# Kernel optimization log

Hardware: AMD Instinct MI355X
Metric: run time of the kernel (lower is better)

Reference implementation:

```python
import math
import jax, jax.numpy as jnp
from jax import lax
import numpy as np

D_MODEL = 1024
BATCH = 8
SEQ = 4096
DEPTH = 4

N_MIXERS = 3
REL_BUCKETS = 32
REL_EXACT = REL_BUCKETS // 2
REL_MAX_DIST = 128
ATTN_HEADS = 16
HEAD_DIM = D_MODEL // ATTN_HEADS
NSA_KV_HEADS = 4
NSA_QPG = ATTN_HEADS // NSA_KV_HEADS
CMP_STRIDE = 16
CMP_LEN = 2 * CMP_STRIDE
CMP_HIDDEN = 2 * HEAD_DIM
SEL_BLOCK = 64
SEL_COUNT = 16
NSA_WINDOW = 512
NSA_QBLOCK = 64
NSA_IN = ATTN_HEADS * HEAD_DIM + 6 * NSA_KV_HEADS * HEAD_DIM + 3 * ATTN_HEADS
HGRN_HEADS = 8
HGRN_KDIM = D_MODEL // HGRN_HEADS
HGRN_VDIM = D_MODEL // HGRN_HEADS
HGRN_CHUNK = 64
SWA_KV_HEADS = 2
SWA_QPG = ATTN_HEADS // SWA_KV_HEADS
SWA_WINDOW = 128
SWA_BLOCK = SWA_WINDOW
SWA_IN = ATTN_HEADS * HEAD_DIM + 2 * SWA_KV_HEADS * HEAD_DIM
D_FF = 2816
LN_EPS = 1e-5
RMS_EPS = 1e-6
NEG_INF = -1e30
N_NSA = len(range(0, DEPTH, N_MIXERS))
N_HGRN = len(range(1, DEPTH, N_MIXERS))
N_SWA = len(range(2, DEPTH, N_MIXERS))


F32 = jnp.float32


def _layer_norm(x, g, b):
    xf = x.astype(F32)
    mu = jnp.mean(xf, axis=-1, keepdims=True)
    xc = xf - mu
    var = jnp.mean(xc * xc, axis=-1, keepdims=True)
    return (xc * lax.rsqrt(var + LN_EPS) * g.astype(F32) + b.astype(F32)).astype(x.dtype)


def _swiglu(x, w_gate, w_up, w_down):
    return (jax.nn.silu(x @ w_gate) * (x @ w_up)) @ w_down


def _t5_bucket(dist):
    n = jnp.maximum(dist, 0)
    nf = jnp.maximum(n, 1).astype(F32)
    large = REL_EXACT + (jnp.log(nf / REL_EXACT) / math.log(REL_MAX_DIST / REL_EXACT)
                         * (REL_BUCKETS - REL_EXACT)).astype(jnp.int32)
    return jnp.where(n < REL_EXACT, n, jnp.minimum(large, REL_BUCKETS - 1))


def _rel_bias(table, dist):
    return jnp.moveaxis(table[_t5_bucket(dist)], -1, 0).astype(F32)


def _masked_softmax(logits, valid):
    p = jax.nn.softmax(jnp.where(valid, logits.astype(F32), NEG_INF), axis=-1)
    return jnp.where(valid, p, 0.0)


def _lower_bounds(lb_param):
    sm = jax.nn.softmax(lb_param.astype(F32), axis=0)
    return jnp.cumsum(sm, axis=0) - sm[0]


def _nsa(x, w_in, w_out, cmp_pos, cmp_w1, cmp_w2, rel_bias):
    B, T, _ = x.shape
    dt = x.dtype
    G, Q, Dh = NSA_KV_HEADS, NSA_QPG, HEAD_DIM
    n_cmp = T // CMP_STRIDE - 1
    n_blk = T // SEL_BLOCK
    n_sel = min(SEL_COUNT, n_blk)
    n_qb = T // NSA_QBLOCK
    scale = Dh ** -0.5
    kvw = G * Dh
    h = x @ w_in
    sizes = [ATTN_HEADS * Dh] + [kvw] * 6
    q, k_c, v_c, k_s, v_s, k_w, v_w, gate = jnp.split(h, np.cumsum(sizes).tolist(), axis=-1)

    def heads(z):
        return z.reshape(B, T, G, Dh)

    def compress(z, pos, w1, w2):
        ch = heads(z).reshape(B, T // CMP_STRIDE, CMP_STRIDE, G, Dh)
        blk = jnp.concatenate([ch[:, :-1], ch[:, 1:]], axis=2) + pos[:, None, :]
        hid = jax.nn.gelu(jnp.einsum('bnlgd,lde->bnge', blk, w1))
        return jnp.einsum('bnge,ed->bgnd', hid, w2)

    kc = compress(k_c, cmp_pos[0], cmp_w1[0], cmp_w2[0])
    vc = compress(v_c, cmp_pos[1], cmp_w1[1], cmp_w2[1])
    cmp_end = CMP_STRIDE * jnp.arange(n_cmp, dtype=jnp.int32) + CMP_LEN - 1
    ci = np.arange(n_cmp)[:, None]
    bj = np.arange(n_blk)[None, :]
    overlap = jnp.asarray(((CMP_STRIDE * ci < SEL_BLOCK * (bj + 1)) &
                           (CMP_STRIDE * ci + CMP_LEN > SEL_BLOCK * bj)).astype(np.float32))

    def sel_blocks(z):
        return heads(z).reshape(B, n_blk, SEL_BLOCK, G, Dh).transpose(0, 3, 1, 2, 4)

    ks, vs = sel_blocks(k_s), sel_blocks(v_s)

    def win_keys(z):
        return jnp.pad(heads(z).transpose(0, 2, 1, 3), ((0, 0), (0, 0), (NSA_WINDOW, 0), (0, 0)))

    kw, vw = win_keys(k_w), win_keys(v_w)
    q_blocks = q.reshape(B, n_qb, NSA_QBLOCK, G, Q, Dh).transpose(1, 0, 3, 4, 2, 5)
    g_blocks = jax.nn.sigmoid(gate.astype(F32)).reshape(B, n_qb, NSA_QBLOCK, G, Q, 3).transpose(1, 0, 3, 4, 2, 5)
    bi = jnp.arange(B)[:, None, None, None]
    gi = jnp.arange(G)[None, :, None, None]
    tab_g = rel_bias.reshape(REL_BUCKETS, G, Q).transpose(1, 0, 2)
    blk_ids = jnp.arange(n_blk, dtype=jnp.int32)
    tok_in_blk = jnp.arange(SEL_BLOCK, dtype=jnp.int32)
    win_off = jnp.arange(NSA_WINDOW + NSA_QBLOCK, dtype=jnp.int32)

    def block(args):
        qb, gb, qi = args
        t = qi * NSA_QBLOCK + jnp.arange(NSA_QBLOCK, dtype=jnp.int32)
        d_c = t[:, None] - cmp_end[None, :]
        l_c = (jnp.einsum('bgqtd,bgnd->bgqtn', qb, kc).astype(F32) * scale
               + _rel_bias(rel_bias, d_c).reshape(G, Q, NSA_QBLOCK, n_cmp))
        p_c = _masked_softmax(l_c, d_c >= 0)
        o_c = jnp.einsum('bgqtn,bgnd->bgqtd', p_c.astype(dt), vc)
        imp = jnp.einsum('bgqtn,nj->bgtj', p_c, overlap)
        cur = (t // SEL_BLOCK)[:, None]
        forced = (blk_ids == 0) | (blk_ids == cur) | (blk_ids == cur - 1)
        imp = jnp.where(blk_ids > cur, -1e9, jnp.where(forced, 1e9, imp))
        _, idx = lax.top_k(imp, n_sel)
        k_g = ks[bi, gi, idx].reshape(B, G, NSA_QBLOCK, n_sel * SEL_BLOCK, Dh)
        v_g = vs[bi, gi, idx].reshape(B, G, NSA_QBLOCK, n_sel * SEL_BLOCK, Dh)
        pos = (idx[..., None] * SEL_BLOCK + tok_in_blk).reshape(B, G, NSA_QBLOCK, n_sel * SEL_BLOCK)
        d_s = t[:, None] - pos
        b_s = tab_g[gi, _t5_bucket(d_s)].transpose(0, 1, 4, 2, 3).astype(F32)
        l_s = jnp.einsum('bgqtd,bgtsd->bgqts', qb, k_g).astype(F32) * scale + b_s
        p_s = _masked_softmax(l_s, (d_s >= 0)[:, :, None])
        o_s = jnp.einsum('bgqts,bgtsd->bgqtd', p_s.astype(dt), v_g)
        start = qi * NSA_QBLOCK
        k_wb = lax.dynamic_slice_in_dim(kw, start, NSA_WINDOW + NSA_QBLOCK, axis=2)
        v_wb = lax.dynamic_slice_in_dim(vw, start, NSA_WINDOW + NSA_QBLOCK, axis=2)
        s_abs = start - NSA_WINDOW + win_off
        d_w = t[:, None] - s_abs[None, :]
        valid_w = (d_w >= 0) & (d_w < NSA_WINDOW) & (s_abs >= 0)[None, :]
        l_w = (jnp.einsum('bgqtd,bgsd->bgqts', qb, k_wb).astype(F32) * scale
               + _rel_bias(rel_bias, d_w).reshape(G, Q, NSA_QBLOCK, NSA_WINDOW + NSA_QBLOCK))
        p_w = _masked_softmax(l_w, valid_w)
        o_w = jnp.einsum('bgqts,bgsd->bgqtd', p_w.astype(dt), v_wb)
        return (gb[..., 0:1] * o_c + gb[..., 1:2] * o_s + gb[..., 2:3] * o_w).astype(dt)

    o = lax.map(block, (q_blocks, g_blocks, jnp.arange(n_qb, dtype=jnp.int32)))
    o = o.transpose(1, 0, 4, 2, 3, 5).reshape(B, T, D_MODEL)
    return o @ w_out


def _hgrn2(x, w_in, w_out, norm_gain, lb):
    B, T, _ = x.shape
    H, K, V, C = HGRN_HEADS, HGRN_KDIM, HGRN_VDIM, HGRN_CHUNK
    n_ch = T // C
    h = (x @ w_in).astype(F32)
    zq, zf, zi, zg = jnp.split(h, 4, axis=-1)
    lbf = lb.astype(F32)
    q = jax.nn.silu(zq)
    log_f = jnp.logaddexp(jnp.log(lbf), jnp.log1p(-lbf) + jax.nn.log_sigmoid(zf))
    k = (1.0 - lbf) * jax.nn.sigmoid(-zf)

    def chunks(z, d):
        return z.reshape(B, n_ch, C, H, d).transpose(1, 0, 3, 2, 4)

    causal = jnp.tril(jnp.ones((C, C), dtype=bool))[None, None, :, :, None]

    def step(S, inp):
        qc, kc, vc, gc = inp
        bcum = jnp.cumsum(gc, axis=2)
        o_inter = jnp.einsum('bhck,bhkv->bhcv', qc * jnp.exp(bcum), S)
        diff = jnp.where(causal, bcum[:, :, :, None, :] - bcum[:, :, None, :, :], -jnp.inf)
        a = jnp.einsum('bhtk,bhsk,bhtsk->bhts', qc, kc, jnp.exp(diff))
        o_intra = jnp.einsum('bhts,bhsv->bhtv', a, vc)
        b_last = bcum[:, :, -1]
        S_new = (jnp.exp(b_last)[..., None] * S
                 + jnp.einsum('bhsk,bhsv->bhkv', kc * jnp.exp(b_last[:, :, None] - bcum), vc))
        return S_new, o_inter + o_intra

    S0 = jnp.zeros((B, H, K, V), F32)
    _, o = lax.scan(step, S0, (chunks(q, K), chunks(k, K), chunks(zi, V), chunks(log_f, K)))
    o = o.transpose(1, 0, 3, 2, 4).reshape(B, T, H, V)
    o = o * lax.rsqrt(jnp.mean(o * o, axis=-1, keepdims=True) + RMS_EPS) * norm_gain.astype(F32)
    o = o * jax.nn.silu(zg.reshape(B, T, H, V))
    return o.reshape(B, T, D_MODEL).astype(x.dtype) @ w_out


def _swa(x, w_in, w_out, sinks, rel_bias):
    B, T, _ = x.shape
    nb = T // SWA_BLOCK
    Kv, Q, Dh, L = SWA_KV_HEADS, SWA_QPG, HEAD_DIM, SWA_BLOCK
    scale = Dh ** -0.5
    h = x @ w_in
    q, k, v = jnp.split(h, [ATTN_HEADS * Dh, ATTN_HEADS * Dh + Kv * Dh], axis=-1)
    q = q.reshape(B, nb, L, Kv, Q, Dh)

    def band(z):
        z = jnp.pad(z.reshape(B, T, Kv, Dh), ((0, 0), (L, 0), (0, 0), (0, 0))).reshape(B, nb + 1, L, Kv, Dh)
        return jnp.concatenate([z[:, :-1], z[:, 1:]], axis=2)

    kb, vb = band(k), band(v)
    tl = jnp.arange(L, dtype=jnp.int32)
    sl = jnp.arange(2 * L, dtype=jnp.int32)
    dist = tl[:, None] + L - sl[None, :]
    bias = _rel_bias(rel_bias, dist).reshape(Kv, Q, L, 2 * L)
    abs_s = jnp.arange(nb, dtype=jnp.int32)[:, None] * L - L + sl[None, :]
    valid = ((dist >= 0) & (dist < SWA_WINDOW))[None] & (abs_s >= 0)[:, None, :]
    logits = jnp.einsum('bntgqd,bnsgd->bngqts', q, kb).astype(F32) * scale + bias
    logits = jnp.where(valid[None, :, None, None], logits, NEG_INF)
    sink = sinks.astype(F32).reshape(Kv, Q)[None, None, :, :, None, None]
    m = jnp.maximum(jnp.max(logits, axis=-1, keepdims=True), sink)
    e = jnp.exp(logits - m)
    p = e / (jnp.sum(e, axis=-1, keepdims=True) + jnp.exp(sink - m))
    o = jnp.einsum('bngqts,bnsgd->bntgqd', p.astype(x.dtype), vb).reshape(B, T, D_MODEL)
    return o @ w_out


def setup_inputs(seed: int = 0) -> dict:
    key = jax.random.key(seed)
    ks = jax.random.split(key, 22)
    beta = (8.0 * DEPTH) ** -0.25
    D = D_MODEL

    def nrm(k, shape, scale):
        return jax.random.normal(k, shape, F32) * scale

# ... rest of the reference not shown
```

## Files before the change

kernel.hip:

```cpp
#include <hip/hip_runtime.h>
#include <hip/hip_cooperative_groups.h>
#include <cstdio>
namespace cg = cooperative_groups;

typedef unsigned short bf16_t;
typedef short bf16x8 __attribute__((ext_vector_type(8)));
typedef short s16x4 __attribute__((ext_vector_type(4)));
typedef float f32x4 __attribute__((ext_vector_type(4)));
typedef float f32x16 __attribute__((ext_vector_type(16)));
typedef unsigned u32x2 __attribute__((ext_vector_type(2)));
typedef unsigned u32x4 __attribute__((ext_vector_type(4)));
#define LAS __attribute__((address_space(3)))
#define DI __device__ __forceinline__

constexpr int MTOK = 32768, DM = 1024, DFF = 2816, SEQ = 4096, NB = 8;
constexpr float ALPHA = 1.681792830507429f;
constexpr size_t MiB = 1ull << 20;
constexpr size_t W_GU1 = 0, W_D1 = 11534336, W_GU2 = 17301504, W_D2 = 28835840, W_IN = 34603008, W_OUT = 42991616,
                 W_W1T = 45088768, W_W2T = 46137344, W_C = 46170112;
constexpr size_t C_GU1 = W_C, C_GU2 = C_GU1 + 2 * 5632 * 4, C_IN = C_GU2 + 2 * 5632 * 4, C_POSB = C_IN + 2 * 4096 * 4,
                 C_LBV = C_POSB + 2 * 256 * 4, C_BTAB = C_LBV + 1024 * 4, C_END = C_BTAB + 16 * 132 * 4;
constexpr size_t WS_TB = 48 * MiB, WS_BIG = 112 * MiB, WS_O = 432 * MiB, WS_MISC = 496 * MiB;
constexpr size_t WS_DSTATS = WS_MISC, WS_STATS = WS_DSTATS + 262144, WS_SUMSQ = WS_STATS + 3 * MiB, WS_KC = WS_SUMSQ + 1 * MiB, WS_VC = WS_KC + 1 * MiB, WS_BAR = WS_VC + 1 * MiB,
                 WS_G13 = WS_BAR + 16384, WS_B13 = WS_G13 + 13 * 4096, WS_END = WS_B13 + 13 * 4096;
static_assert(C_END <= 48 * MiB, "weights region");
constexpr int LDS_BYTES = 144 * 1024;

struct P {
  const float *x, *rel_bias, *ln_gain, *ln_bias, *f1g, *f1u, *f1d, *f2g, *f2u, *f2d, *nsa_win, *nsa_wout, *nsa_pos, *nsa_w1, *nsa_w2,
      *hg_win, *hg_wout, *hg_gain, *hg_lb, *swa_win, *swa_wout, *swa_sinks;
  float* out; unsigned char* ws;
  int rep_nsa, rep_conv, rep_cmp, rep_misc, rep_down, rep_hg, rep_epi, rep_pad;
};

DI unsigned pk2(float a, float b) { typedef __bf16 bf2 __attribute__((ext_vector_type(2))); bf2 v; v[0] = (__bf16)a; v[1] = (__bf16)b; return __builtin_bit_cast(unsigned, v); }
DI bf16_t f2bf(float a) { return __builtin_bit_cast(unsigned short, (__bf16)a); }
DI float bf2f(bf16_t v) { return __uint_as_float(((unsigned)v) << 16); }
DI int lane_id_() { int l; asm volatile("v_mbcnt_lo_u32_b32 %0, -1, 0\n\tv_mbcnt_hi_u32_b32 %0, -1, %0" : "=v"(l)); return l; }
DI float sigmoidf_(float v) { return __builtin_amdgcn_rcpf(1.0f + __builtin_amdgcn_exp2f(-1.4426950408889634f * v)); }


#define XB_TMO      128
#define XB_XCNT(j)  (256  + 64 * (j))
#define XB_XSUB(j)  (1280 + 64 * (j))
#define XB_XGEN(j)  (2304 + 64 * (j))
#define XB_TOP      3328
#define XB_TOPGEN   3392
#define XCD_BAR_WORDS 3456
#define XB_SPIN_CAP (1u << 20)
DI unsigned xb_ld(unsigned* p)              { return __hip_atomic_load(p, __ATOMIC_RELAXED, __HIP_MEMORY_SCOPE_AGENT); }
DI unsigned xb_add(unsigned* p, unsigned v) { return __hip_atomic_fetch_add(p, v, __ATOMIC_RELAXED, __HIP_MEMORY_SCOPE_AGENT); }
DI unsigned xb_xcc_id() { return (unsigned)__builtin_amdgcn_s_getreg((3 << 11) | 20) & 0xFu; }
#define XB_SPIN(cond, bar) do { unsigned _sp = 0; while (cond) { __builtin_amdgcn_s_sleep(1); \
    if ((++_sp & 255u) == 0u) { if (xb_ld(&(bar)[XB_TMO])) break; if (_sp > XB_SPIN_CAP) { atomicAdd(&(bar)[XB_TMO], 1u); break; } } } } while (0)
struct XcdBarrier { unsigned* bar; unsigned x; volatile LAS unsigned* st; };
DI XcdBarrier xcd_barrier_post(int wv, unsigned* bar, volatile LAS unsigned* st) {
  XcdBarrier b; b.bar = bar; b.x = xb_xcc_id(); b.st = st;
  if (wv == 0 && lane_id_() == 0) (void)xb_add(&bar[XB_XCNT(b.x)], 1u);
  return b;
}
DI void xcd_barrier_complete(unsigned* bar, unsigned x, unsigned& nloc, unsigned& nx) {
  const unsigned G = gridDim.x * gridDim.y * gridDim.z;
  unsigned sum, cnt, mine, sp = 0u;
  for (;;) {
    sum = 0u; cnt = 0u; mine = 0u;
#pragma unroll 1
    for (unsigned j = 0; j < 16; ++j) { const unsigned c = xb_ld(&bar[XB_XCNT(j)]); sum += c; cnt += (c > 0u) ? 1u : 0u; mine = (j == x) ? c : mine; }
    if (sum == G) break;
    __builtin_amdgcn_s_sleep(1);
    if ((++sp & 255u) == 0u) { if (xb_ld(&bar[XB_TMO])) break; if (sp > XB_SPIN_CAP) { atomicAdd(&bar[XB_TMO], 1u); break; } }
  }
  nloc = mine > 0u ? mine : 1u; nx = cnt > 0u ? cnt : 1u;
}
DI void xcd_barrier(int wv, const XcdBarrier& b) {
  asm volatile("s_waitcnt vmcnt(0)" ::: "memory");
  __syncthreads();
  if (wv == 0 && lane_id_() == 0) {
    unsigned* bar = b.bar;
    __builtin_amdgcn_s_waitcnt(0);
    unsigned nloc = b.st[0], nx = b.st[1];
    if (nloc == 0u) { xcd_barrier_complete(bar, b.x, nloc, nx); b.st[0] = nloc; b.st[1] = nx; }
    const unsigned old = xb_add(&bar[XB_XSUB(b.x)], 1u);
    const unsigned gen = old / nloc;
    if (old + 1u == (gen + 1u) * nloc) {
      __builtin_amdgcn_fence(__ATOMIC_RELEASE, "agent");
      asm volatile("s_waitcnt vmcnt(0)" ::: "memory");
      const unsigned og = xb_add(&bar[XB_TOP], 1u);
      const unsigned tg = og / nx;
      if (og + 1u == (tg + 1u) * nx) xb_add(&bar[XB_TOPGEN], 1u);
      else XB_SPIN(xb_ld(&bar[XB_TOPGEN]) == tg, bar);
      __builtin_amdgcn_fence(__ATOMIC_ACQUIRE, "agent");
// ... 184 lines not shown
};
struct EpiIn {
  int mode; bf16_t* h; int ld; const float* stats; const float* c1; const float* c2; const float* lbv;
  bf16_t *hq, *hk, *hv, *hg; _Float16* hlf; int reps;
  template <int SECT>
  DI void body(const f32x4 (&acc)[2][2][4][2], const pg8::Unit& u, int wr, int wc, int fr, int fq) const {
    const int col0 = u.pn * 256 + wc * 32 + 8 * fq;
#pragma unroll
    for (int ai = 0; ai < 2; ++ai)
#pragma unroll
      for (int m = 0; m < 4; ++m) {
        const int row = u.pm * 256 + ai * 128 + wr * 64 + m * 16 + fr; float a, bb, mu, rstd; row_affine(stats, row, a, bb, mu, rstd);
#pragma unroll
        for (int bj = 0; bj < 2; ++bj) {
          const int col = col0 + bj * 128;
          f32x4 v[2];
#pragma unroll
          for (int n = 0; n < 2; ++n) v[n] = acc[ai][bj][m][n] * a + (*(const f32x4*)(c1 + col + 4 * n)) * bb + *(const f32x4*)(c2 + col + 4 * n);
          if (SECT < 0) { u32x4 w; w[0] = pk2(v[0][0], v[0][1]); w[1] = pk2(v[0][2], v[0][3]); w[2] = pk2(v[1][0], v[1][1]); w[3] = pk2(v[1][2], v[1][3]); *(u32x4*)(h + (size_t)row * ld + col) = w; }
          else {
            const int cc = col & 1023; const size_t off = (size_t)row * 1024 + cc;
            if (SECT == 0 || SECT == 3) { u32x4 w;
#pragma unroll
              for (int n = 0; n < 2; ++n) { w[2 * n] = pk2(v[n][0] * sigmoidf_(v[n][0]), v[n][1] * sigmoidf_(v[n][1])); w[2 * n + 1] = pk2(v[n][2] * sigmoidf_(v[n][2]), v[n][3] * sigmoidf_(v[n][3])); }
              *(u32x4*)((SECT == 0 ? hq : hg) + off) = w; }
            else if (SECT == 1) {
              typedef _Float16 h8 __attribute__((ext_vector_type(8))); h8 lf; u32x4 w;
#pragma unroll
              for (int n = 0; n < 2; ++n) { const f32x4 lb = *(const f32x4*)(lbv + cc + 4 * n); float kk[4];
#pragma unroll
                for (int j = 0; j < 4; ++j) { kk[j] = (1.0f - lb[j]) * __builtin_amdgcn_rcpf(1.0f + __builtin_amdgcn_exp2f(1.4426950408889634f * v[n][j])); lf[4 * n + j] = (_Float16)__logf(1.0f - kk[j]); }
                w[2 * n] = pk2(kk[0], kk[1]); w[2 * n + 1] = pk2(kk[2], kk[3]); }
              *(u32x4*)(hk + off) = w; *(h8*)(hlf + off) = lf;
            }
            else { u32x4 w; w[0] = pk2(v[0][0], v[0][1]); w[1] = pk2(v[0][2], v[0][3]); w[2] = pk2(v[1][0], v[1][1]); w[3] = pk2(v[1][2], v[1][3]); *(u32x4*)(hv + off) = w; }
          }
        }
        asm volatile("" ::: "memory");
      }
  }
  DI void operator()(const f32x4 (&acc)[2][2][4][2], const pg8::Unit& u, int wr, int wc, int fr, int fq) const {
    if (mode == 0) body<-1>(acc, u, wr, wc, fr, fq);
    else { const int sect = u.pn >> 2;
      if (sect == 0) body<0>(acc, u, wr, wc, fr, fq); else if (sect == 1) body<1>(acc, u, wr, wc, fr, fq); else if (sect == 2) body<2>(acc, u, wr, wc, fr, fq); else body<3>(acc, u, wr, wc, fr, fq); }
  }
};

DI void conv_strip(int wv, LAS unsigned char* lds, const float* src, int ldn, int K, int n0, int nvalid, bf16_t* dst, int dstrow0, const float* g, const float* b, float* c1, float* c2, bool perm = true) {
  LAS bf16_t* tile = (LAS bf16_t*)lds;
  LAS float* red = (LAS float*)(lds + 64 * 72 * 2);
  int tid_ = wv * 64 + lane_id_(); asm volatile("" : "+v"(tid_)); const int tid = tid_, kr = tid >> 4, nc = (tid & 15) * 4;
  const bool colok = (n0 + nc) < nvalid;
  float s1[4] = {0.f, 0.f, 0.f, 0.f}, s2[4] = {0.f, 0.f, 0.f, 0.f};
  for (int k0 = 0; k0 < K; k0 += 64) {
    f32x4 w[2];
#pragma unroll
    for (int rr = 0; rr < 2; ++rr) { const int k = k0 + kr + rr * 32; w[rr] = colok ? *(const f32x4*)(src + (size_t)k * ldn + n0 + nc) : (f32x4){0.f, 0.f, 0.f, 0.f}; }
    __syncthreads();
#pragma unroll
    for (int rr = 0; rr < 2; ++rr) { const int k = k0 + kr + rr * 32; const float gk = g ? g[k] : 1.0f, bk = b ? b[k] : 0.0f;
#pragma unroll
      for (int j = 0; j < 4; ++j) { const bf16_t v = f2bf(w[rr][j] * gk); tile[(nc + j) * 72 + kr + rr * 32] = v; s1[j] += bf2f(v); s2[j] += bk * w[rr][j]; } }
    __syncthreads();
    { const int n = tid >> 3, kc = (tid & 7) * 8; const int cc = n & 31, slot = (n & 32) + (perm ? 16 * ((cc >> 2) & 1) + 4 * (cc >> 3) + (cc & 3) : cc);
      *(u32x4*)(dst + (size_t)(dstrow0 + slot) * K + k0 + kc) = *(const LAS u32x4*)(tile + n * 72 + kc); }
  }
  if (c1) {
    __syncthreads();
#pragma unroll
    for (int j = 0; j < 4; ++j) { red[kr * 64 + nc + j] = s1[j]; red[2048 + kr * 64 + nc + j] = s2[j]; }
    __syncthreads();
    if (tid < 128) { const int n = tid & 63, which = tid >> 6; float s = 0.f; for (int i = 0; i < 32; ++i) s += red[which * 2048 + i * 64 + n]; (which ? c2 : c1)[dstrow0 + n] = s; }
  }
  __syncthreads();
}

DI void convert_phase(int wv, const P& p_, int L, LAS unsigned char* lds) {
  P p = p_; { size_t z_ = 0; asm volatile("" : "+s"(z_)); p.ws = p_.ws + z_; }
  const int kind = L % 3, slot = L / 3;
  const int nin = kind == 0 ? 44 : (kind == 1 ? 64 : 20);
  const int njobs = 208 + nin + 16 + (kind == 0 ? 6 : 0);
  unsigned char* ws = p.ws;
  for (int j = blockIdx.x; j < njobs; j += gridDim.x) {
    if (j < 208) {
      const int f = j / 104, jj = j % 104;
      const float* lg = p.ln_gain + (size_t)(L * 3 + (f == 0 ? -1 : 1)) * DM; const float* lbias = p.ln_bias + (size_t)(L * 3 + (f == 0 ? -1 : 1)) * DM;
      const bool fold = !(L == 0 && f == 0);
      float* cbase = (float*)(ws + (f == 0 ? C_GU1 : C_GU2));
      if (jj < 88) {
        const int up = jj / 44, s = jj % 44, n0 = s * 64;
        const float* src = (f == 0 ? (up ? p.f1u : p.f1g) : (up ? p.f2u : p.f2g)) + (size_t)L * DM * DFF;
        conv_strip(wv, lds, src, DFF, DM, n0, DFF, (bf16_t*)(ws + (f == 0 ? W_GU1 : W_GU2)), (n0 >> 7) * 256 + (n0 & 127) + up * 128, fold ? lg : nullptr, fold ? lbias : nullptr, cbase, cbase + 5632);
      } else {
        const int s = jj - 88;
        const float* src = (f == 0 ? p.f1d : p.f2d) + (size_t)L * DFF * DM;
        conv_strip(wv, lds, src, DM, DFF, s * 64, DM, (bf16_t*)(ws + (f == 0 ? W_D1 : W_D2)), s * 64, nullptr, nullptr, nullptr, nullptr);
      }
    } else if (j < 208 + nin) {
      const int s = j - 208; const float* lg = p.ln_gain + (size_t)(L * 3) * DM; const float* lbias = p.ln_bias + (size_t)(L * 3) * DM;
      const float* src = kind == 0 ? p.nsa_win + (size_t)slot * DM * 2608 : (kind == 1 ? p.hg_win + (size_t)slot * DM * 4096 : p.swa_win + (size_t)slot * DM * 1280);
      const int ldn = kind == 0 ? 2608 : (kind == 1 ? 4096 : 1280);
      float* cbase = (float*)(ws + C_IN);
      conv_strip(wv, lds, src, ldn, DM, s * 64, ldn, (bf16_t*)(ws + W_IN), s * 64, lg, lbias, cbase, cbase + 4096);
    } else if (j < 208 + nin + 16) {
      const int s = j - 208 - nin;
      const float* src = kind == 0 ? p.nsa_wout + (size_t)slot * DM * DM : (kind == 1 ? p.hg_wout + (size_t)slot * DM * DM : p.swa_wout + (size_t)slot * DM * DM);
      conv_strip(wv, lds, src, DM, DM, s * 64, DM, (bf16_t*)(ws + W_OUT), s * 64, nullptr, nullptr, nullptr, nullptr);
    } else {
      const int s = j - 208 - nin - 16;
      if (s < 4) { const int kv = s >> 1, st = s & 1; float* pb = (float*)(ws + C_POSB) + kv * 256;
        conv_strip(wv, lds, p.nsa_w1 + ((size_t)slot * 2 + kv) * 2048 * 128, 128, 2048, st * 64, 128, (bf16_t*)(ws + W_W1T) + (size_t)kv * 128 * 2048, st * 64, nullptr, p.nsa_pos + ((size_t)slot * 2 + kv) * 2048, pb + 128, pb, false); }
      else { const int kv = s - 4; conv_strip(wv, lds, p.nsa_w2 + ((size_t)slot * 2 + kv) * 128 * 64, 64, 128, 0, 64, (bf16_t*)(ws + W_W2T) + (size_t)kv * 64 * 128, 0, nullptr, nullptr, nullptr, nullptr, false); }
    }
  }
}

DI void init_phase(int wv, const P& p_) {
  P p = p_; { size_t z_ = 0; asm volatile("" : "+s"(z_)); p.ws = p_.ws + z_; }
  int tid_ = wv * 64 + lane_id_(); asm volatile("" : "+v"(tid_)); const size_t gtid = (size_t)blockIdx.x * 512 + tid_, gsz = (size_t)gridDim.x * 512;
  for (size_t i = gtid; i < (4 * MiB) / 16; i += gsz) ((f32x4*)(p.ws + WS_STATS))[i] = (f32x4){0.f, 0.f, 0.f, 0.f};
  for (size_t i = gtid; i < (size_t)MTOK; i += gsz) { ((float*)(p.ws + WS_DSTATS))[2 * i] = 0.f; ((float*)(p.ws + WS_DSTATS))[2 * i + 1] = 1024.0f * (1.0f - 1e-5f); }
  if (gtid < 13 * 1024) { ((float*)(p.ws + WS_G13))[gtid] = gtid < 1024 ? 1.0f : p.ln_gain[gtid - 1024]; ((float*)(p.ws + WS_B13))[gtid] = gtid < 1024 ? 0.0f : p.ln_bias[gtid - 1024]; }
  for (size_t i = gtid; i < (size_t)MTOK * DM / 4; i += gsz) { const f32x4 v = ((const f32x4*)p.x)[i]; u32x2 w; w.x = pk2(v[0], v[1]); w.y = pk2(v[2], v[3]); ((u32x2*)(p.ws + WS_TB))[i] = w; }
  if (gtid < 16 * 132) { const int hd = (int)gtid / 132, d = (int)gtid % 132; int bk;
    if (d < 16) bk = d; else { const float v = logf((float)d / 16.0f) / 2.0794415416798357f * 16.0f; bk = 16 + (int)v; if (bk > 31 || d >= 128) bk = 31; }
    ((float*)(p.ws + C_BTAB))[gtid] = p.rel_bias[bk * 16 + hd]; }
  if (gtid < 1024) { const float a0 = p.hg_lb[gtid], a1 = p.hg_lb[1024 + gtid], a2 = p.hg_lb[2048 + gtid], a3 = p.hg_lb[3072 + gtid];
    const float mx = fmaxf(fmaxf(a0, a1), fmaxf(a2, a3)); const float e0 = expf(a0 - mx), e1 = expf(a1 - mx), e2 = expf(a2 - mx), e3 = expf(a3 - mx);
    ((float*)(p.ws + C_LBV))[gtid] = e1 / (e0 + e1 + e2 + e3); }
}

DI void final_ln(int wv, const P& p_, const float* stats, const float* g, const float* b) {
  P p = p_; { size_t z_ = 0; asm volatile("" : "+s"(z_)); p.ws = p_.ws + z_; }
  int tid_ = wv * 64 + lane_id_(); asm volatile("" : "+v"(tid_)); const size_t gtid = (size_t)blockIdx.x * 512 + tid_, gsz = (size_t)gridDim.x * 512;
  for (size_t i = gtid; i < (size_t)MTOK * DM / 4; i += gsz) {
    const int row = (int)(i >> 8), c = (int)(i & 255) * 4; float a, bb, mu, rstd; row_affine(stats, row, a, bb, mu, rstd);
    const f32x4 v = ((const f32x4*)p.out)[i]; ((f32x4*)p.out)[i] = (v - mu) * rstd * (*(const f32x4*)(g + c)) + *(const f32x4*)(b + c);
  }
}
#define MFMA32(a, b, c) __builtin_amdgcn_mfma_f32_32x32x16_bf16((a), (b), (c), 0, 0, 0)
#define MFMA16(a, b, c) __builtin_amdgcn_mfma_f32_16x16x32_bf16((a), (b), (c), 0, 0, 0)
DI int crow(int reg, int h) { return (reg & 3) + 8 * (reg >> 2) + 4 * h; }
constexpr int KS_STRIDE = 72;

struct KVRegs { u32x4 k; bf16x8 v; };
DI void kv_load(KVRegs& r, const bf16_t* kg, const bf16_t* vg, size_t ldg, int tid) {
  asm volatile("" : "+v"(tid));
  const int key = tid >> 3, d8 = (tid & 7) * 8;
  r.k = *(const u32x4*)(kg + (size_t)key * ldg + d8); r.v = *(const bf16x8*)(vg + (size_t)key * ldg + d8);
}
DI void kv_store(const KVRegs& r, LAS bf16_t* Ks, LAS bf16_t* Vt, int vstride, int vcol0, int tid) {
  asm volatile("" : "+v"(tid));
  const int key = tid >> 3, d8 = (tid & 7) * 8;
  *(LAS u32x4*)(Ks + key * KS_STRIDE + d8) = r.k;
#pragma unroll
  for (int i = 0; i < 8; ++i) Vt[(d8 + i) * vstride + vcol0 + key] = (bf16_t)r.v[i];
}
DI void attn_scores(const LAS bf16_t* Ks, const bf16x8 (&qf)[4], int r, int h, f32x16 (&s)[2]) {
#pragma unroll
  for (int sub = 0; sub < 2; ++sub) {
    f32x16 a;
#pragma unroll
    for (int i = 0; i < 16; ++i) a[i] = 0.f;
#pragma unroll
    for (int ks = 0; ks < 4; ++ks) { const bf16x8 kf = *(const LAS bf16x8*)(Ks + (sub * 32 + r) * KS_STRIDE + ks * 16 + 8 * h); a = MFMA32(kf, qf[ks], a); }
    s[sub] = a;
  }
}
constexpr float QK_SCALE2 = 0.125f * 1.4426950408889634f;
DI void attn_logits(f32x16 (&s)[2], int t, int tw, int nt, int h, int base, int stride, int dmax, bool ok, const LAS float* btl) {
  const int dmin = tw - (base + 63 * stride), dmaxw = tw + nt - 1 - base;
  const bool far = dmin >= 128, interior = dmin >= 0 && dmaxw < dmax;
  const float bfar = btl[128];
  if (far && interior) {
#pragma unroll
    for (int sub = 0; sub < 2; ++sub)
#pragma unroll
      for (int reg = 0; reg < 16; ++reg) s[sub][reg] = ok ? s[sub][reg] * QK_SCALE2 + bfar : -1e30f;
  } else if (far) {
#pragma unroll
    for (int sub = 0; sub < 2; ++sub)
#pragma unroll
      for (int reg = 0; reg < 16; ++reg) {
        const int kk = sub * 32 + crow(reg, h); const int d = t - (base + kk * stride);
        const bool valid = (d >= 0) && (d < dmax) && ok;
        s[sub][reg] = valid ? s[sub][reg] * QK_SCALE2 + bfar : -1e30f;
      }
  } else {
#pragma unroll
    for (int sub = 0; sub < 2; ++sub)
#pragma unroll
      for (int reg = 0; reg < 16; ++reg) {
        const int kk = sub * 32 + crow(reg, h); const int d = t - (base + kk * stride);
        const bool valid = (d >= 0) && (d < dmax) && ok;
        const int di = d < 0 ? 0 : (d > 128 ? 128 : d);
        const float bsv = btl[di];
        const float x = s[sub][reg] * QK_SCALE2 + bsv;
        s[sub][reg] = valid ? x : -1e30f;
      }
  }
}
DI void attn_pv(const LAS bf16_t* Vt, int vstride, const f32x16 (&p)[2], f32x16 (&O)[2], int r, int h) {
#pragma unroll
  for (int sub = 0; sub < 2; ++sub)
#pragma unroll
    for (int s2 = 0; s2 < 2; ++s2) {
      u32x4 pp;
#pragma unroll
      for (int j = 0; j < 4; ++j) pp[j] = pk2(p[sub][8 * s2 + 2 * j], p[sub][8 * s2 + 2 * j + 1]);
      const bf16x8 pf = __builtin_bit_cast(bf16x8, pp);
#pragma unroll
      for (int dt = 0; dt < 2; ++dt) {
        const LAS bf16_t* vp = Vt + (dt * 32 + r) * vstride + sub * 32 + 16 * s2 + 4 * h;
        const s16x4 lo = *(const LAS s16x4*)vp, hi = *(const LAS s16x4*)(vp + 8);
        const bf16x8 vf = __builtin_shufflevector(lo, hi, 0, 1, 2, 3, 4, 5, 6, 7);
        O[dt] = MFMA32(vf, pf, O[dt]);
      }
    }
}
template <bool WITH_O>
DI void attn_online(f32x16 (&s)[2], float& m, float& l, f32x16 (&O)[2]) {
  float mx = -1e30f;
#pragma unroll
  for (int sub = 0; sub < 2; ++sub)
#pragma unroll
    for (int reg = 0; reg < 16; ++reg) mx = fmaxf(mx, s[sub][reg]);
  mx = fmaxf(mx, __shfl_xor(mx, 32));
  const float mn = fmaxf(m, mx);
  const bool grow = mn > m;
  float ls = 0.f;
#pragma unroll
  for (int sub = 0; sub < 2; ++sub)
#pragma unroll
    for (int reg = 0; reg < 16; ++reg) { const float e = __builtin_amdgcn_exp2f(s[sub][reg] - mn); s[sub][reg] = e; ls += e; }
  if (__any(grow)) {
    const float al = __builtin_amdgcn_exp2f(m - mn); m = mn;
    l = l * al + ls;
    if (WITH_O) {
#pragma unroll
      for (int dt = 0; dt < 2; ++dt)
#pragma unroll
        for (int reg = 0; reg < 16; ++reg) O[dt][reg] *= al;
    }
  } else l += ls;
}
DI void attn_tile(const LAS bf16_t* Ks, const LAS bf16_t* Vt, int vstride, const bf16x8 (&qf)[4], f32x16 (&O)[2], float& m, float& l,
                  int t, int tw, int nt, int r, int h, int base, int stride, int dmax, bool ok, const LAS float* btl) {
  f32x16 s[2];
  attn_scores(Ks, qf, r, h, s);
  attn_logits(s, t, tw, nt, h, base, stride, dmax, ok, btl);
  attn_online<true>(s, m, l, O);
  attn_pv(Vt, vstride, s, O, r, h);
}
DI void zero_o(f32x16 (&O)[2]) {
#pragma unroll
  for (int dt = 0; dt < 2; ++dt)
#pragma unroll
    for (int reg = 0; reg < 16; ++reg) O[dt][reg] = 0.f;
}

DI void nsa_compress_phase(int wv, const P& p_, LAS unsigned char* lds) {
  P p = p_; { size_t z_ = 0; asm volatile("" : "+s"(z_)); p.ws = p_.ws + z_; }
  const bf16_t* hb = (const bf16_t*)(p.ws + WS_BIG); const int ld = 2816;
  int tid_ = wv * 64 + lane_id_(); asm volatile("" : "+v"(tid_)); const int tid = tid_, wid = wv, lane = tid & 63, fr = lane & 15, fq = lane >> 4;
  const int pw = wid & 3, half = wid >> 2;
  LAS bf16_t* hid = (LAS bf16_t*)lds + pw * 16 * 136;
  LAS f32x4* part = (LAS f32x4*)(lds + 32768) + pw * 8 * 64;
  for (int base = blockIdx.x * 4; base < 1024; base += gridDim.x * 4) {
    const int task = base + pw;
    const int kv = task >> 9, b = (task >> 6) & 7, g = (task >> 4) & 3, n0 = (task & 15) * 16;
    const bf16_t* w1t = (const bf16_t*)(p.ws + W_W1T) + (size_t)kv * 128 * 2048; const bf16_t* w2t = (const bf16_t*)(p.ws + W_W2T) + (size_t)kv * 64 * 128;
    const float* posb = (const float*)(p.ws + C_POSB) + kv * 256;
    const int colb = 1024 + kv * 256 + g * 64;
    int n = n0 + fr; if (n > 254) n = 254;
    f32x4 acc[8];
#pragma unroll
    for (int i = 0; i < 8; ++i) acc[i] = (f32x4){0.f, 0.f, 0.f, 0.f};
#pragma unroll 2
    for (int l = 16 * half; l < 16 * half + 16; ++l) {
#pragma unroll
      for (int dk = 0; dk < 2; ++dk) {
        const bf16x8 af = *(const bf16x8*)(hb + (size_t)(b * SEQ + 16 * n + l) * ld + colb + dk * 32 + fq * 8);
#pragma unroll
        for (int nt = 0; nt < 8; ++nt) { const bf16x8 bfr = *(const bf16x8*)(w1t + (size_t)(nt * 16 + fr) * 2048 + l * 64 + dk * 32 + fq * 8); acc[nt] = MFMA16(af, bfr, acc[nt]); }
      }
    }
    if (half) {
#pragma unroll
      for (int nt = 0; nt < 8; ++nt) part[nt * 64 + lane] = acc[nt];
    }
    __syncthreads();
    if (!half) {
#pragma unroll
      for (int nt = 0; nt < 8; ++nt) { const float pbv = posb[nt * 16 + fr]; const f32x4 o2 = part[nt * 64 + lane];
#pragma unroll
        for (int j = 0; j < 4; ++j) { const float v = acc[nt][j] + o2[j] + pbv; const float u = 0.7978845608028654f * (v + 0.044715f * v * v * v); const float th = 1.0f - 2.0f * __builtin_amdgcn_rcpf(1.0f + __expf(2.0f * u));
          hid[(4 * fq + j) * 136 + nt * 16 + fr] = f2bf(0.5f * v * (1.0f + th)); } }
    }
    __syncthreads();
    if (!half) {
      f32x4 o[4];
#pragma unroll
      for (int i = 0; i < 4; ++i) o[i] = (f32x4){0.f, 0.f, 0.f, 0.f};
#pragma unroll
// ... 149 lines not shown
    const int tw = t0 + 4 * wid, t = tw + tl, head = kv * 8 + hd;
    const int lo = t0 - 127, first = lo <= 0 ? 0 : (lo >> 6), last = (t0 + 31) >> 6;
    KVRegs kvr; { const size_t go = (size_t)(b * SEQ + first * 64) * ld + kv * 64; kv_load(kvr, hb + go + 1024, hb + go + 1152, ld, tid); }
    __syncthreads();
    for (int i = tid; i < 8 * 132; i += 512) BT[i] = ((const float*)(p.ws + C_BTAB))[kv * 8 * 132 + i] * 1.4426950408889634f;
    const size_t rowoff = (size_t)(b * SEQ + t) * ld;
    bf16x8 qf[4];
#pragma unroll
    for (int ks = 0; ks < 4; ++ks) qf[ks] = *(const bf16x8*)(hb + rowoff + head * 64 + ks * 16 + 8 * h);
    const LAS float* btl = BT + hd * 132;
    float m = p.swa_sinks[slot * 16 + head] * 1.4426950408889634f, l = (h == 0) ? 1.0f : 0.0f;
    f32x16 O[2]; zero_o(O);
#pragma unroll 1
    for (int j = first; j <= last; ++j) {
      kv_store(kvr, KsB[buf], VtB[buf], 68, 0, tid);
      __syncthreads();
      if (j < last) { const size_t go = (size_t)(b * SEQ + (j + 1) * 64) * ld + kv * 64; kv_load(kvr, hb + go + 1024, hb + go + 1152, ld, tid); }
      attn_tile(KsB[buf], VtB[buf], 68, qf, O, m, l, t, tw, 4, r, h, j * 64, 1, 128, true, btl);
      buf ^= 1;
    }
    const float lt = l + __shfl_xor(l, 32); const float sc = 1.0f / lt;
    bf16_t* op = ob + (size_t)(b * SEQ + t) * DM + head * 64;
#pragma unroll
    for (int dt = 0; dt < 2; ++dt)
#pragma unroll
      for (int i4 = 0; i4 < 4; ++i4) { u32x2 w; w.x = pk2(sc * O[dt][4 * i4], sc * O[dt][4 * i4 + 1]); w.y = pk2(sc * O[dt][4 * i4 + 2], sc * O[dt][4 * i4 + 3]); *(u32x2*)(op + dt * 32 + 8 * i4 + 4 * h) = w; }
  }
}
constexpr size_t HG_Q = WS_BIG, HG_K = WS_BIG + 64 * MiB, HG_V = WS_BIG + 128 * MiB, HG_G = WS_BIG + 192 * MiB, HG_LF = WS_BIG + 256 * MiB;
DI void hgrn_scan_phase(int wv, const P& p_, LAS unsigned char* lds, float* sumsq) {
  P p = p_; { size_t z_ = 0; asm volatile("" : "+s"(z_)); p.ws = p_.ws + z_; }
  const bf16_t* hq = (const bf16_t*)(p.ws + HG_Q); const bf16_t* hk = (const bf16_t*)(p.ws + HG_K); const bf16_t* hv = (const bf16_t*)(p.ws + HG_V);
  const _Float16* hlf = (const _Float16*)(p.ws + HG_LF);
  bf16_t* oraw = (bf16_t*)(p.ws + WS_TB);
  LAS bf16_t* Q = (LAS bf16_t*)lds; LAS bf16_t* Kr = (LAS bf16_t*)(lds + 17408); LAS float* BC = (LAS float*)(lds + 34816); LAS bf16_t* KDT = (LAS bf16_t*)(lds + 68608);
  LAS bf16_t* VT = (LAS bf16_t*)(lds + 87040); LAS bf16_t* ST = (LAS bf16_t*)(lds + 91648); LAS bf16_t* AB = (LAS bf16_t*)(lds + 100352);
  LAS float* SEG = (LAS float*)(lds + 109568); LAS float* DEC = (LAS float*)(lds + 111616); LAS _Float16* LF = (LAS _Float16*)(lds + 112128);
  int tid_ = wv * 64 + lane_id_(); asm volatile("" : "+v"(tid_)); const int tid = tid_, wid = tid >> 6, lane = tid & 63, fr = lane & 15, fq = lane >> 4;
  for (int it = blockIdx.x; it < 256; it += gridDim.x) {
    const int b = it >> 5, hh = (it >> 2) & 7, vq = it & 3;
    __syncthreads();
    for (int i = tid; i < 32 * 136 / 2; i += 512) ((LAS unsigned*)ST)[i] = 0u;
    f32x4 sreg[2]; sreg[0] = (f32x4){0.f, 0.f, 0.f, 0.f}; sreg[1] = sreg[0];
    u32x4 pq[2], pkk[2], plf[2], pv;
    const size_t gb = (size_t)(b * SEQ) * 1024 + hh * 128;
    auto prefetch = [&](int c) {
#pragma unroll
      for (int i = 0; i < 2; ++i) { const int idx = tid + 512 * i, row = idx >> 4, c8 = (idx & 15) * 8; const size_t off = gb + (size_t)(c * 64 + row) * 1024 + c8;
        pq[i] = *(const u32x4*)(hq + off); pkk[i] = *(const u32x4*)(hk + off); plf[i] = *(const u32x4*)(hlf + off); }
      if (tid < 256) { const int row = tid >> 2, c8 = (tid & 3) * 8; pv = *(const u32x4*)(hv + gb + (size_t)(c * 64 + row) * 1024 + vq * 32 + c8); }
    };
    prefetch(0);
    for (int c = 0; c < 64; ++c) {
      __syncthreads();
#pragma unroll
      for (int i = 0; i < 2; ++i) { const int idx = tid + 512 * i, row = idx >> 4, c8 = (idx & 15) * 8;
        *(LAS u32x4*)(Q + row * 136 + c8) = pq[i]; *(LAS u32x4*)(Kr + row * 136 + c8) = pkk[i]; *(LAS u32x4*)(LF + row * 128 + c8) = plf[i]; }
      if (tid < 256) { const int row = tid >> 2, c8 = (tid & 3) * 8; const bf16x8 vv = __builtin_bit_cast(bf16x8, pv);
#pragma unroll
        for (int i = 0; i < 8; ++i) VT[(c8 + i) * 72 + row] = (bf16_t)vv[i]; }
      if (c + 1 < 64) prefetch(c + 1);
      __syncthreads();
      const int kx = tid & 127, seg = tid >> 7;
      float bl[16];
      { float run = 0.f;
#pragma unroll
        for (int i = 0; i < 16; ++i) { run += (float)LF[(16 * seg + i) * 128 + kx]; bl[i] = run; }
        SEG[seg * 128 + kx] = run; }
      __syncthreads();
      { float pre = 0.f, blast = 0.f;
#pragma unroll
        for (int s2 = 0; s2 < 4; ++s2) { const float v = SEG[s2 * 128 + kx]; blast += v; if (s2 < seg) pre += v; }
        u32x4 w0, w1; float kd[16];
#pragma unroll
        for (int i = 0; i < 16; ++i) { const float bc = pre + bl[i]; BC[(16 * seg + i) * 132 + kx] = bc; kd[i] = bf2f(Kr[(16 * seg + i) * 136 + kx]) * __expf(blast - bc); }
#pragma unroll
        for (int j = 0; j < 4; ++j) { w0[j] = pk2(kd[2 * j], kd[2 * j + 1]); w1[j] = pk2(kd[8 + 2 * j], kd[8 + 2 * j + 1]); }
        *(LAS u32x4*)(KDT + kx * 72 + 16 * seg) = w0; *(LAS u32x4*)(KDT + kx * 72 + 16 * seg + 8) = w1;
        if (seg == 0) DEC[kx] = __expf(blast); }
      __syncthreads();
      const int mt = wid >> 1, vt = wid & 1;
      f32x4 oacc = (f32x4){0.f, 0.f, 0.f, 0.f}, a0 = oacc, a1 = oacc;
      const int J0 = 2 * vt;
#pragma unroll
      for (int ks = 0; ks < 4; ++ks) {
        const int kb = 32 * ks + 8 * fq, trow = 16 * mt + fr;
        const bf16x8 qv = *(const LAS bf16x8*)(Q + trow * 136 + kb);
        const f32x4 bc0 = *(const LAS f32x4*)(BC + trow * 132 + kb), bc1 = *(const LAS f32x4*)(BC + trow * 132 + kb + 4);
        const f32x4 r0 = *(const LAS f32x4*)(BC + (16 * mt) * 132 + kb), r1 = *(const LAS f32x4*)(BC + (16 * mt) * 132 + kb + 4);
        u32x4 ai, aq;
#pragma unroll
        for (int j = 0; j < 4; ++j) {
          const float q0 = bf2f((bf16_t)qv[2 * j]), q1 = bf2f((bf16_t)qv[2 * j + 1]);
          const float b0 = j < 2 ? bc0[2 * j] : bc1[2 * j - 4], b1 = j < 2 ? bc0[2 * j + 1] : bc1[2 * j - 3];
          const float rr0 = j < 2 ? r0[2 * j] : r1[2 * j - 4], rr1 = j < 2 ? r0[2 * j + 1] : r1[2 * j - 3];
          ai[j] = pk2(q0 * __expf(b0), q1 * __expf(b1)); aq[j] = pk2(q0 * __expf(b0 - rr0), q1 * __expf(b1 - rr1));
        }
        const bf16x8 sb = *(const LAS bf16x8*)(ST + (16 * vt + fr) * 136 + kb);
        oacc = MFMA16(__builtin_bit_cast(bf16x8, ai), sb, oacc);
#pragma unroll
        for (int jj = 0; jj < 2; ++jj) {
          const int J = J0 + jj; if (J > mt) continue;
          const int srow = 16 * J + fr;
          const bf16x8 kv = *(const LAS bf16x8*)(Kr + srow * 136 + kb);
          const f32x4 c0 = *(const LAS f32x4*)(BC + srow * 132 + kb), c1 = *(const LAS f32x4*)(BC + srow * 132 + kb + 4);
          u32x4 bk;
#pragma unroll
          for (int j = 0; j < 4; ++j) {
            const float k0 = bf2f((bf16_t)kv[2 * j]), k1 = bf2f((bf16_t)kv[2 * j + 1]);
            const float b0 = j < 2 ? c0[2 * j] : c1[2 * j - 4], b1 = j < 2 ? c0[2 * j + 1] : c1[2 * j - 3];
            const float rr0 = j < 2 ? r0[2 * j] : r1[2 * j - 4], rr1 = j < 2 ? r0[2 * j + 1] : r1[2 * j - 3];
            bk[j] = pk2(k0 * __expf(fminf(rr0 - b0, 80.f)), k1 * __expf(fminf(rr1 - b1, 80.f)));
          }
          if (jj == 0) a0 = MFMA16(__builtin_bit_cast(bf16x8, aq), __builtin_bit_cast(bf16x8, bk), a0);
          else a1 = MFMA16(__builtin_bit_cast(bf16x8, aq), __builtin_bit_cast(bf16x8, bk), a1);
        }
      }
#pragma unroll
      for (int jj = 0; jj < 2; ++jj) { const int J = J0 + jj;
#pragma unroll
        for (int reg = 0; reg < 4; ++reg) { const int tt = 16 * mt + 4 * fq + reg, ss = 16 * J + fr; const float v = jj == 0 ? a0[reg] : a1[reg];
          AB[tt * 72 + ss] = (J <= mt && ss <= tt) ? f2bf(v) : (bf16_t)0; } }
      __syncthreads();
#pragma unroll
      for (int k2 = 0; k2 < 2; ++k2) {
        const bf16x8 af = *(const LAS bf16x8*)(AB + (16 * mt + fr) * 72 + 32 * k2 + 8 * fq);
        const bf16x8 vb = *(const LAS bf16x8*)(VT + (16 * vt + fr) * 72 + 32 * k2 + 8 * fq);
        oacc = MFMA16(af, vb, oacc);
      }
#pragma unroll
      for (int reg = 0; reg < 4; ++reg) {
        const int tok = b * SEQ + c * 64 + 16 * mt + 4 * fq + reg; const float v = oacc[reg];
        oraw[(size_t)tok * 1024 + hh * 128 + vq * 32 + 16 * vt + fr] = f2bf(v);
        float sq = v * v; sq += __shfl_xor(sq, 1); sq += __shfl_xor(sq, 2); sq += __shfl_xor(sq, 4); sq += __shfl_xor(sq, 8);
        if (fr == 0) atomicAdd(sumsq + (size_t)tok * 8 + hh, sq);
      }
      { const f32x4 dc = *(const LAS f32x4*)(DEC + 16 * wid + 4 * fq);
        sreg[0] *= dc; sreg[1] *= dc;
#pragma unroll
        for (int k2 = 0; k2 < 2; ++k2) {
          const bf16x8 af = *(const LAS bf16x8*)(KDT + (16 * wid + fr) * 72 + 32 * k2 + 8 * fq);
#pragma unroll
          for (int v2 = 0; v2 < 2; ++v2) { const bf16x8 vb = *(const LAS bf16x8*)(VT + (16 * v2 + fr) * 72 + 32 * k2 + 8 * fq); sreg[v2] = MFMA16(af, vb, sreg[v2]); }
        }
#pragma unroll
        for (int v2 = 0; v2 < 2; ++v2) { u32x2 w; w.x = pk2(sreg[v2][0], sreg[v2][1]); w.y = pk2(sreg[v2][2], sreg[v2][3]); *(LAS u32x2*)(ST + (16 * v2 + fr) * 136 + 16 * wid + 4 * fq) = w; }
      }
    }
  }
}
DI void hgrn_norm_phase(int wv, const P& p_, int slot) {
  P p = p_; { size_t z_ = 0; asm volatile("" : "+s"(z_)); p.ws = p_.ws + z_; }
  const bf16_t* oraw = (const bf16_t*)(p.ws + WS_TB); const bf16_t* hg = (const bf16_t*)(p.ws + HG_G); const float* sumsq = (const float*)(p.ws + WS_SUMSQ);
  bf16_t* ob = (bf16_t*)(p.ws + WS_O); const float* gain = p.hg_gain + slot * 128;
  int tid_ = wv * 64 + lane_id_(); asm volatile("" : "+v"(tid_)); const size_t gtid = (size_t)blockIdx.x * 512 + tid_, gsz = (size_t)gridDim.x * 512;
  for (size_t i = gtid; i < (size_t)MTOK * 1024 / 8; i += gsz) {
    const size_t e = i * 8; const int row = (int)(e >> 10), col = (int)(e & 1023), hh = col >> 7, vv = col & 127;
    const float rs = rsqrtf(sumsq[(size_t)row * 8 + hh] * (1.0f / 128.0f) + 1e-6f);
    const bf16x8 o8 = *(const bf16x8*)(oraw + e), g8 = *(const bf16x8*)(hg + e);
    u32x4 w;
#pragma unroll
    for (int j = 0; j < 4; ++j) w[j] = pk2(bf2f((bf16_t)o8[2 * j]) * rs * gain[vv + 2 * j] * bf2f((bf16_t)g8[2 * j]), bf2f((bf16_t)o8[2 * j + 1]) * rs * gain[vv + 2 * j + 1] * bf2f((bf16_t)g8[2 * j + 1]));
    *(u32x4*)(ob + e) = w;
  }
}
#define REP_NSA 1
#define REP_CONV 1
#define REP_CMP 1
#define REP_MISC 1
#define REP_DOWN 1
#define REP_HG 1
#define REP_EPI 1
#ifndef SKIP_MIXERS
#define SKIP_MIXERS 0
#endif
__global__ void __launch_bounds__(512, 2) mega_fwd(P p) {
// ... 90 lines not shown
```

Measured before the change: 9.277 ms.

## Use LDS-only barriers, prefetch conv strip, DPP transpose V, fast attention path

Several unrelated changes. Block-wide __syncthreads is swapped for a barrier that waits only on LDS counters, so global prefetches can stay in flight across it. The weight conversion strip now loads the next K tile before the barrier, which overlaps the global load with the LDS work. The V transpose store swaps halves between lane pairs with DPP and writes 32-bit words instead of eight 16-bit scattered stores. Attention blocks that lie fully in the far-bucket region skip the per-element bias and mask and use a constant bias, and the rescale of the running output is skipped when the max does not change. The custom barrier relies on no global-memory dependency crossing it, and the fast path adds branching and a separate code path to keep correct.

```diff
diff --git a/kernel.hip b/kernel.hip
--- a/kernel.hip
+++ b/kernel.hip
@@ -37,6 +37,7 @@
 DI bf16_t f2bf(float a) { return __builtin_bit_cast(unsigned short, (__bf16)a); }
 DI float bf2f(bf16_t v) { return __uint_as_float(((unsigned)v) << 16); }
 DI int lane_id_() { int l; asm volatile("v_mbcnt_lo_u32_b32 %0, -1, 0\n\tv_mbcnt_hi_u32_b32 %0, -1, %0" : "=v"(l)); return l; }
+DI void lds_barrier() { asm volatile("s_waitcnt lgkmcnt(0)\n\ts_barrier" ::: "memory"); }
 DI float sigmoidf_(float v) { return __builtin_amdgcn_rcpf(1.0f + __builtin_amdgcn_exp2f(-1.4426950408889634f * v)); }
 
 
@@ -327,16 +328,20 @@
   int tid_ = wv * 64 + lane_id_(); asm volatile("" : "+v"(tid_)); const int tid = tid_, kr = tid >> 4, nc = (tid & 15) * 4;
   const bool colok = (n0 + nc) < nvalid;
   float s1[4] = {0.f, 0.f, 0.f, 0.f}, s2[4] = {0.f, 0.f, 0.f, 0.f};
+  f32x4 w[2];
+#pragma unroll
+  for (int rr = 0; rr < 2; ++rr) w[rr] = colok ? *(const f32x4*)(src + (size_t)(kr + rr * 32) * ldn + n0 + nc) : (f32x4){0.f, 0.f, 0.f, 0.f};
   for (int k0 = 0; k0 < K; k0 += 64) {
-    f32x4 w[2];
-#pragma unroll
-    for (int rr = 0; rr < 2; ++rr) { const int k = k0 + kr + rr * 32; w[rr] = colok ? *(const f32x4*)(src + (size_t)k * ldn + n0 + nc) : (f32x4){0.f, 0.f, 0.f, 0.f}; }
-    __syncthreads();
+    lds_barrier();
 #pragma unroll
     for (int rr = 0; rr < 2; ++rr) { const int k = k0 + kr + rr * 32; const float gk = g ? g[k] : 1.0f, bk = b ? b[k] : 0.0f;
 #pragma unroll
       for (int j = 0; j < 4; ++j) { const bf16_t v = f2bf(w[rr][j] * gk); tile[(nc + j) * 72 + kr + rr * 32] = v; s1[j] += bf2f(v); s2[j] += bk * w[rr][j]; } }
-    __syncthreads();
+    if (k0 + 64 < K) {
+#pragma unroll
+      for (int rr = 0; rr < 2; ++rr) w[rr] = colok ? *(const f32x4*)(src + (size_t)(k0 + 64 + kr + rr * 32) * ldn + n0 + nc) : (f32x4){0.f, 0.f, 0.f, 0.f};
+    }
+    lds_barrier();
     { const int n = tid >> 3, kc = (tid & 7) * 8; const int cc = n & 31, slot = (n & 32) + (perm ? 16 * ((cc >> 2) & 1) + 4 * (cc >> 3) + (cc & 3) : cc);
       *(u32x4*)(dst + (size_t)(dstrow0 + slot) * K + k0 + kc) = *(const LAS u32x4*)(tile + n * 72 + kc); }
   }
@@ -428,8 +433,16 @@
   asm volatile("" : "+v"(tid));
   const int key = tid >> 3, d8 = (tid & 7) * 8;
   *(LAS u32x4*)(Ks + key * KS_STRIDE + d8) = r.k;
-#pragma unroll
-  for (int i = 0; i < 8; ++i) Vt[(d8 + i) * vstride + vcol0 + key] = (bf16_t)r.v[i];
+  const u32x4 vd = __builtin_bit_cast(u32x4, r.v);
+  const bool odd = key & 1;
+  const unsigned s0 = odd ? vd[0] : vd[2], s1 = odd ? vd[1] : vd[3];
+  const unsigned x0 = (unsigned)__builtin_amdgcn_update_dpp(0, (int)s0, 0x128, 0xf, 0xf, false), x1 = (unsigned)__builtin_amdgcn_update_dpp(0, (int)s1, 0x128, 0xf, 0xf, false);
+  const unsigned m0 = odd ? vd[2] : vd[0], m1 = odd ? vd[3] : vd[1];
+  const unsigned lo0 = odd ? x0 : m0, hi0 = odd ? m0 : x0, lo1 = odd ? x1 : m1, hi1 = odd ? m1 : x1;
+  LAS unsigned* vp = (LAS unsigned*)(Vt + (d8 + (odd ? 4 : 0)) * vstride + vcol0 + (key & ~1));
+  const int rs = vstride >> 1;
+  vp[0] = (lo0 & 0xffffu) | (hi0 << 16); vp[rs] = (lo0 >> 16) | (hi0 & 0xffff0000u);
+  vp[2 * rs] = (lo1 & 0xffffu) | (hi1 << 16); vp[3 * rs] = (lo1 >> 16) | (hi1 & 0xffff0000u);
 }
 DI void attn_scores(const LAS bf16_t* Ks, const bf16x8 (&qf)[4], int r, int h, f32x16 (&s)[2]) {
 #pragma unroll
@@ -523,8 +536,44 @@
                   int t, int tw, int nt, int r, int h, int base, int stride, int dmax, bool ok, const LAS float* btl) {
   f32x16 s[2];
   attn_scores(Ks, qf, r, h, s);
-  attn_logits(s, t, tw, nt, h, base, stride, dmax, ok, btl);
-  attn_online<true>(s, m, l, O);
+  const int dmin = tw - (base + 63 * stride), dmaxw = tw + nt - 1 - base;
+  float mn, ls = 0.f;
+  if (dmin >= 128 && dmaxw < dmax) {
+    const float cl = ok ? QK_SCALE2 : 0.f, bl = ok ? btl[128] : -1e30f;
+    float mr = -3e38f;
+#pragma unroll
+    for (int sub = 0; sub < 2; ++sub)
+#pragma unroll
+      for (int reg = 0; reg < 16; ++reg) mr = fmaxf(mr, s[sub][reg]);
+    float mx = mr * cl + bl; mx = fmaxf(mx, __shfl_xor(mx, 32));
+    mn = fmaxf(m, mx);
+    const float off = bl - mn;
+#pragma unroll
+    for (int sub = 0; sub < 2; ++sub)
+#pragma unroll
+      for (int reg = 0; reg < 16; ++reg) { const float e = __builtin_amdgcn_exp2f(s[sub][reg] * cl + off); s[sub][reg] = e; ls += e; }
+  } else {
+    attn_logits(s, t, tw, nt, h, base, stride, dmax, ok, btl);
+    float mx = -1e30f;
+#pragma unroll
+    for (int sub = 0; sub < 2; ++sub)
+#pragma unroll
+      for (int reg = 0; reg < 16; ++reg) mx = fmaxf(mx, s[sub][reg]);
+    mx = fmaxf(mx, __shfl_xor(mx, 32));
+    mn = fmaxf(m, mx);
+#pragma unroll
+    for (int sub = 0; sub < 2; ++sub)
+#pragma unroll
+      for (int reg = 0; reg < 16; ++reg) { const float e = __builtin_amdgcn_exp2f(s[sub][reg] - mn); s[sub][reg] = e; ls += e; }
+  }
+  if (__any(mn > m)) {
+    const float al = __builtin_amdgcn_exp2f(m - mn); m = mn;
+    l = l * al + ls;
+#pragma unroll
+    for (int dt = 0; dt < 2; ++dt)
+#pragma unroll
+      for (int reg = 0; reg < 16; ++reg) O[dt][reg] *= al;
+  } else l += ls;
   attn_pv(Vt, vstride, s, O, r, h);
 }
 DI void zero_o(f32x16 (&O)[2]) {
@@ -780,7 +829,7 @@
     };
     prefetch(0);
     for (int c = 0; c < 64; ++c) {
-      __syncthreads();
+      lds_barrier();
 #pragma unroll
       for (int i = 0; i < 2; ++i) { const int idx = tid + 512 * i, row = idx >> 4, c8 = (idx & 15) * 8;
         *(LAS u32x4*)(Q + row * 136 + c8) = pq[i]; *(LAS u32x4*)(Kr + row * 136 + c8) = pkk[i]; *(LAS u32x4*)(LF + row * 128 + c8) = plf[i]; }
@@ -788,14 +837,14 @@
 #pragma unroll
         for (int i = 0; i < 8; ++i) VT[(c8 + i) * 72 + row] = (bf16_t)vv[i]; }
       if (c + 1 < 64) prefetch(c + 1);
-      __syncthreads();
+      lds_barrier();
       const int kx = tid & 127, seg = tid >> 7;
       float bl[16];
       { float run = 0.f;
 #pragma unroll
         for (int i = 0; i < 16; ++i) { run += (float)LF[(16 * seg + i) * 128 + kx]; bl[i] = run; }
         SEG[seg * 128 + kx] = run; }
-      __syncthreads();
+      lds_barrier();
       { float pre = 0.f, blast = 0.f;
 #pragma unroll
         for (int s2 = 0; s2 < 4; ++s2) { const float v = SEG[s2 * 128 + kx]; blast += v; if (s2 < seg) pre += v; }
@@ -806,7 +855,7 @@
         for (int j = 0; j < 4; ++j) { w0[j] = pk2(kd[2 * j], kd[2 * j + 1]); w1[j] = pk2(kd[8 + 2 * j], kd[8 + 2 * j + 1]); }
         *(LAS u32x4*)(KDT + kx * 72 + 16 * seg) = w0; *(LAS u32x4*)(KDT + kx * 72 + 16 * seg + 8) = w1;
         if (seg == 0) DEC[kx] = __expf(blast); }
-      __syncthreads();
+      lds_barrier();
       const int mt = wid >> 1, vt = wid & 1;
       f32x4 oacc = (f32x4){0.f, 0.f, 0.f, 0.f}, a0 = oacc, a1 = oacc;
       const int J0 = 2 * vt;
@@ -849,7 +898,7 @@
 #pragma unroll
         for (int reg = 0; reg < 4; ++reg) { const int tt = 16 * mt + 4 * fq + reg, ss = 16 * J + fr; const float v = jj == 0 ? a0[reg] : a1[reg];
           AB[tt * 72 + ss] = (J <= mt && ss <= tt) ? f2bf(v) : (bf16_t)0; } }
-      __syncthreads();
+      lds_barrier();
 #pragma unroll
       for (int k2 = 0; k2 < 2; ++k2) {
         const bf16x8 af = *(const LAS bf16x8*)(AB + (16 * mt + fr) * 72 + 32 * k2 + 8 * fq);
```

Result: no change. 9.233 ms (-0.5%).
